# Performance work log

Hardware: AMD Instinct MI355X
Metric: run time of the kernel (lower is better)

The kernel has to match this reference:

```python
"""Hybrid macaron decoder layer with parallel head groups (Hymba-style integration).

Per layer (pre-RMSNorm everywhere, residual stream shared by all sub-layers):
  x = x + 1/2 * SwiGLU_1(RMSNorm(x))                          # macaron half-step FFN (before mixing)
  h = RMSNorm(x)
  z = h @ W_in   (one combined projection; columns partitioned among head groups)
     -> [u_A | v_A]                 : chunked causal spatial-gating MLP groups (mixer A)
     -> [c_q | c_kv | k_rope]        : multi-head latent attention groups (mixer B)
  y = concat(RMSNorm_g(A(u_A, v_A)), RMSNorm_h(B(c_q, c_kv, k_rope))) @ W_out
  x = x + y
  x = x + 1/2 * SwiGLU_2(RMSNorm(x))                          # macaron half-step FFN (after mixing)

Inputs:  x (BATCH, SEQ, D_MODEL) float32, positions (BATCH, SEQ) int32, per-layer weights
         stacked along a leading DEPTH axis.
Output:  (BATCH, SEQ, D_MODEL) float32.
"""
import jax, jax.numpy as jnp
from jax import lax

D_MODEL = 2048
BATCH = 16
SEQ = 2048
DEPTH = 1

MIX_WIDTH = D_MODEL
GMLP_WIDTH = MIX_WIDTH // 2
GMLP_GROUP_DIM = 128
GMLP_GROUPS = GMLP_WIDTH // GMLP_GROUP_DIM
GMLP_CHUNK = 128
V_HEAD_DIM = 128
MLA_HEADS = (MIX_WIDTH - GMLP_WIDTH) // V_HEAD_DIM
QK_NOPE_DIM = 128
QK_ROPE_DIM = 64
QK_HEAD_DIM = QK_NOPE_DIM + QK_ROPE_DIM
Q_LORA_RANK = 512
KV_LORA_RANK = 512
ROPE_THETA = 10000.0
ATTN_BLOCK = 128
IN_COLS = 2 * GMLP_WIDTH + Q_LORA_RANK + KV_LORA_RANK + QK_ROPE_DIM
D_FF = 5504
EPS = 1e-6


def rmsnorm(x, g):
    """RMS normalisation over the last axis, statistics in float32."""
    x32 = x.astype(jnp.float32)
    y = x32 * lax.rsqrt(jnp.mean(x32 * x32, axis=-1, keepdims=True) + EPS)
    return (y * g.astype(jnp.float32)).astype(x.dtype)


def swiglu(x, w_gate, w_up, w_down):
    return (jax.nn.silu(x @ w_gate) * (x @ w_up)) @ w_down


def rope_tables(positions):
    """positions (B,S) int32 -> cos, sin of shape (B,S,1,QK_ROPE_DIM//2), float32."""
    half = QK_ROPE_DIM // 2
    inv_freq = 1.0 / (ROPE_THETA ** (jnp.arange(half, dtype=jnp.float32) / half))
    ang = positions.astype(jnp.float32)[..., None] * inv_freq
    return jnp.cos(ang)[:, :, None, :], jnp.sin(ang)[:, :, None, :]


def apply_rope(x, cos, sin):
    """Half-split rotary on x (B,S,H,QK_ROPE_DIM)."""
    x1, x2 = jnp.split(x.astype(jnp.float32), 2, axis=-1)
    return jnp.concatenate([x1 * cos - x2 * sin, x2 * cos + x1 * sin], axis=-1).astype(x.dtype)


def gmlp_mixer(z, v_norm_g, w_s, b_s):
    """Chunked causal spatial gating: u * (tril(W_s) v + b) inside each 128-position chunk.
    z: (B,S,2*GMLP_WIDTH); w_s: (G,T,T); b_s: (G,T). Returns (B,S,GMLP_WIDTH)."""
    B, S, _ = z.shape
    z = jax.nn.gelu(z, approximate=False)
    u, v = jnp.split(z, 2, axis=-1)
    v = rmsnorm(v, v_norm_g)
    n_chunks = S // GMLP_CHUNK
    v = v.reshape(B, n_chunks, GMLP_CHUNK, GMLP_GROUPS, GMLP_GROUP_DIM)
    w_causal = jnp.tril(w_s)
    mixed = jnp.einsum('gts,bcsgd->bctgd', w_causal, v) + b_s.T[None, None, :, :, None]
    return u * mixed.reshape(B, S, GMLP_WIDTH)


def mla_mixer(c_q, c_kv, k_rope, cos, sin, q_norm_g, w_q_up, kv_norm_g, w_kv_up,
              q_head_g, k_head_g):
    """Multi-head latent attention with decoupled rotary key and per-head QK RMS-norm.
    c_q (B,S,Q_LORA_RANK), c_kv (B,S,KV_LORA_RANK), k_rope (B,S,QK_ROPE_DIM).
    Returns (B,S,MLA_HEADS,V_HEAD_DIM)."""
    B, S, _ = c_q.shape
    q = (rmsnorm(c_q, q_norm_g) @ w_q_up).reshape(B, S, MLA_HEADS, QK_HEAD_DIM)
    kv = (rmsnorm(c_kv, kv_norm_g) @ w_kv_up).reshape(B, S, MLA_HEADS, QK_NOPE_DIM + V_HEAD_DIM)
    k_nope, v = jnp.split(kv, [QK_NOPE_DIM], axis=-1)
    k_r = jnp.broadcast_to(k_rope[:, :, None, :], (B, S, MLA_HEADS, QK_ROPE_DIM))
    k = jnp.concatenate([k_nope, k_r], axis=-1)
    q = rmsnorm(q, q_head_g)
    k = rmsnorm(k, k_head_g)
    q = jnp.concatenate([q[..., :QK_NOPE_DIM], apply_rope(q[..., QK_NOPE_DIM:], cos, sin)], axis=-1)
    k = jnp.concatenate([k[..., :QK_NOPE_DIM], apply_rope(k[..., QK_NOPE_DIM:], cos, sin)], axis=-1)
    scale = QK_HEAD_DIM ** -0.5
    outs = []
    for i in range(S // ATTN_BLOCK):
        q_blk = q[:, i * ATTN_BLOCK:(i + 1) * ATTN_BLOCK]
        kv_len = (i + 1) * ATTN_BLOCK
        s = jnp.einsum('bqhd,bkhd->bhqk', q_blk, k[:, :kv_len]).astype(jnp.float32) * scale
        q_pos = i * ATTN_BLOCK + jnp.arange(ATTN_BLOCK)
        mask = q_pos[:, None] >= jnp.arange(kv_len)[None, :]
        s = jnp.where(mask[None, None], s, jnp.float32(-1e30))
        p = jax.nn.softmax(s, axis=-1).astype(v.dtype)
        outs.append(jnp.einsum('bhqk,bkhd->bqhd', p, v[:, :kv_len]))
    return jnp.concatenate(outs, axis=1)


def setup_inputs(seed: int = 0) -> dict:
    key = jax.random.key(seed)
    ks = jax.random.split(key, 32)
    f32 = jnp.float32

    def normal(k, shape, scale):
        return jax.random.normal(k, shape, f32) * scale

    def gain(k, shape):
        return 1.0 + 0.05 * jax.random.normal(k, shape, f32)

    L = DEPTH
    x = jax.random.normal(ks[0], (BATCH, SEQ, D_MODEL), f32)
    offsets = jax.random.randint(ks[1], (BATCH, 1), 0, 4096, dtype=jnp.int32)
    positions = (offsets + jnp.arange(SEQ, dtype=jnp.int32)[None, :]).astype(jnp.int32)
    return {
        "x": x,
        "positions": positions,
        "ffn1_norm_g": gain(ks[2], (L, D_MODEL)),
        "ffn1_w_gate": normal(ks[3], (L, D_MODEL, D_FF), D_MODEL ** -0.5),
        "ffn1_w_up": normal(ks[4], (L, D_MODEL, D_FF), D_MODEL ** -0.5),
        "ffn1_w_down": normal(ks[5], (L, D_FF, D_MODEL), D_FF ** -0.5),
        "mix_norm_g": gain(ks[6], (L, D_MODEL)),
        "w_in": normal(ks[7], (L, D_MODEL, IN_COLS), D_MODEL ** -0.5),
        "gmlp_v_norm_g": gain(ks[8], (L, GMLP_WIDTH)),
        "gmlp_w_s": normal(ks[9], (L, GMLP_GROUPS, GMLP_CHUNK, GMLP_CHUNK), 0.5 * GMLP_CHUNK ** -0.5),
        "gmlp_b_s": 1.0 + 0.1 * jax.random.normal(ks[10], (L, GMLP_GROUPS, GMLP_CHUNK), f32),
        "mla_q_norm_g": gain(ks[11], (L, Q_LORA_RANK)),
        "mla_w_q_up": normal(ks[12], (L, Q_LORA_RANK, MLA_HEADS * QK_HEAD_DIM), Q_LORA_RANK ** -0.5),
        "mla_kv_norm_g": gain(ks[13], (L, KV_LORA_RANK)),
        "mla_w_kv_up": normal(ks[14], (L, KV_LORA_RANK, MLA_HEADS * (QK_NOPE_DIM + V_HEAD_DIM)), KV_LORA_RANK ** -0.5),
        "mla_q_head_g": gain(ks[15], (L, QK_HEAD_DIM)),
        "mla_k_head_g": gain(ks[16], (L, QK_HEAD_DIM)),
        "gmlp_out_g": gain(ks[17], (L, GMLP_GROUPS, GMLP_GROUP_DIM)),
        "mla_out_g": gain(ks[18], (L, MLA_HEADS, V_HEAD_DIM)),
        "w_out": normal(ks[19], (L, MIX_WIDTH, D_MODEL), MIX_WIDTH ** -0.5),
        "ffn2_norm_g": gain(ks[20], (L, D_MODEL)),
        "ffn2_w_gate": normal(ks[21], (L, D_MODEL, D_FF), D_MODEL ** -0.5),
        "ffn2_w_up": normal(ks[22], (L, D_MODEL, D_FF), D_MODEL ** -0.5),
        "ffn2_w_down": normal(ks[23], (L, D_FF, D_MODEL), D_FF ** -0.5),
    }


def reference(x, positions, ffn1_norm_g, ffn1_w_gate, ffn1_w_up, ffn1_w_down, mix_norm_g, w_in,
              gmlp_v_norm_g, gmlp_w_s, gmlp_b_s, mla_q_norm_g, mla_w_q_up, mla_kv_norm_g,
              mla_w_kv_up, mla_q_head_g, mla_k_head_g, gmlp_out_g, mla_out_g, w_out,
              ffn2_norm_g, ffn2_w_gate, ffn2_w_up, ffn2_w_down):
    B, S, _ = x.shape
    cos, sin = rope_tables(positions)
    split_pts = [2 * GMLP_WIDTH, 2 * GMLP_WIDTH + Q_LORA_RANK,
                 2 * GMLP_WIDTH + Q_LORA_RANK + KV_LORA_RANK]
    for l in range(DEPTH):
        x = x + 0.5 * swiglu(rmsnorm(x, ffn1_norm_g[l]), ffn1_w_gate[l], ffn1_w_up[l], ffn1_w_down[l])
        h = rmsnorm(x, mix_norm_g[l])
        z = h @ w_in[l]
        z_a, c_q, c_kv, k_rope = jnp.split(z, split_pts, axis=-1)
        y_a = gmlp_mixer(z_a, gmlp_v_norm_g[l], gmlp_w_s[l], gmlp_b_s[l])
        y_a = rmsnorm(y_a.reshape(B, S, GMLP_GROUPS, GMLP_GROUP_DIM), gmlp_out_g[l])
        y_b = mla_mixer(c_q, c_kv, k_rope, cos, sin, mla_q_norm_g[l], mla_w_q_up[l],
                        mla_kv_norm_g[l], mla_w_kv_up[l], mla_q_head_g[l], mla_k_head_g[l])
        y_b = rmsnorm(y_b, mla_out_g[l])
        y = jnp.concatenate([y_a.reshape(B, S, GMLP_WIDTH), y_b.reshape(B, S, MLA_HEADS * V_HEAD_DIM)], axis=-1)
        x = x + y @ w_out[l]
        x = x + 0.5 * swiglu(rmsnorm(x, ffn2_norm_g[l]), ffn2_w_gate[l], ffn2_w_up[l], ffn2_w_down[l])
    return x
```

## Files before the change

### kernel.hip

```cpp
#include <hip/hip_runtime.h>
#include <hip/hip_cooperative_groups.h>
#include <cstdio>
#include <cstdint>
#include <cstddef>
namespace cg = cooperative_groups;

#ifndef MK_MULTI
#define MK_MULTI 0
#endif

constexpr int BATCH = 16, SEQ = 2048, DM = 2048, MTOK = BATCH * SEQ, DFF = 5504, NGU = 2 * DFF;
constexpr int ZLD = 3328;
constexpr int NH = 8, QKD = 192, VD = 128, QW = NH * QKD  ;
constexpr float EPS = 1e-6f;

namespace pg8 {
#define PG8_LAS __attribute__((address_space(3)))
typedef unsigned short bf16_t;
typedef short bf16x8 __attribute__((ext_vector_type(8)));
typedef float f32x4 __attribute__((ext_vector_type(4)));
typedef float f32x2 __attribute__((ext_vector_type(2)));
typedef unsigned u32x4 __attribute__((ext_vector_type(4)));
typedef unsigned u32x2 __attribute__((ext_vector_type(2)));
typedef __bf16 bf16x2_t __attribute__((ext_vector_type(2)));
// ... 106 lines not shown
#pragma unroll
    for (int i = 0; i < 2; ++i) { int R, C; stage_rc(tid * 16 + i * 8192, R, C); const int Rb = (R & ~31) + perm32(R & 31);
        voffA[i] = (unsigned)(R * g.lda + C) * 2u; voffB[i] = (unsigned)(Rb * g.ldb + C) * 2u; }
    const size_t kstep = (size_t)(BK * 2);
    const size_t hstepA = (size_t)HALF * g.lda * 2, hstepB = (size_t)HALF * g.ldb * 2;
    const size_t tstepA = 2 * hstepA, tstepB = 2 * hstepB;
    const unsigned ldsw = (unsigned)wid * 1024u;
    const int aoff = lds_byte(wr * 64 + fr, fq * 8), boff = lds_byte(wc * 32 + fr, fq * 8);
#define PG8_SA(b, h) (((b) * 2 + (h)) * HTB)
#define PG8_SB(b, h) ((4 + (b) * 2 + (h)) * HTB)
#define PG8_STAGE(bufoff, gbase, voff) do { _Pragma("unroll") for (int _i = 0; _i < 2; ++_i) \
        __builtin_amdgcn_global_load_lds((const unsigned*)((const char*)(gbase) + (voff)[_i]), (PG8_LAS unsigned*)(lds + (bufoff) + ldsw + _i * 8192), 16, 0, 0); } while (0)
#define PG8_LDA(dst, b, h) do { _Pragma("unroll") for (int m = 0; m < 4; ++m) _Pragma("unroll") for (int k = 0; k < 2; ++k) dst[m][k] = *(const PG8_LAS bf16x8*)(lds + PG8_SA(b, h) + aoff + m * 2048 + k * 1024); } while (0)
#define PG8_LDB(dst, b, h) do { _Pragma("unroll") for (int n = 0; n < 2; ++n) _Pragma("unroll") for (int k = 0; k < 2; ++k) dst[n][k] = *(const PG8_LAS bf16x8*)(lds + PG8_SB(b, h) + boff + n * 2048 + k * 1024); } while (0)
#define PG8_MMA(ai, bj, At, Bt) do { __builtin_amdgcn_s_setprio(1); _Pragma("unroll") for (int m = 0; m < 4; ++m) _Pragma("unroll") for (int n = 0; n < 2; ++n) _Pragma("unroll") for (int k = 0; k < 2; ++k) \
        acc[ai][bj][m][n] = __builtin_amdgcn_mfma_f32_16x16x32_bf16(Bt[n][k], At[m][k], acc[ai][bj][m][n], 0, 0, 0); __builtin_amdgcn_s_setprio(0); } while (0)
#define PG8_WAIT_V(n) asm volatile("s_waitcnt vmcnt(" #n ")" ::: "memory")
#define PG8_WAIT_L(n) asm volatile("s_waitcnt lgkmcnt(" #n ")" ::: "memory")
#define PG8_BAR __builtin_amdgcn_s_barrier()
#define PG8_SCHED __builtin_amdgcn_sched_barrier(0)
    Unit cur, nxt; int ui = 0;
    if (!S.next(0, cur)) return;
    f32x4 acc[2][2][4][2];
#pragma unroll
    for (int a = 0; a < 2; ++a)
#pragma unroll
        for (int b = 0; b < 2; ++b)
#pragma unroll
            for (int m = 0; m < 4; ++m)
#pragma unroll
                for (int n = 0; n < 2; ++n) acc[a][b][m][n] = (f32x4){0.f, 0.f, 0.f, 0.f};
    bf16x8 At[4][2], B0[2][2], B1[2][2];
    const char* cA = (const char*)g.A + (size_t)cur.pm * tstepA; const char* cB = (const char*)g.Bt + (size_t)cur.pn * tstepB;
    PG8_STAGE(PG8_SB(0, 0), cB, voffB); PG8_STAGE(PG8_SB(0, 1), cB + hstepB, voffB); PG8_STAGE(PG8_SA(0, 0), cA, voffA); PG8_STAGE(PG8_SA(0, 1), cA + hstepA, voffA);
    if (wr == 1) PG8_BAR;
    PG8_WAIT_V(2); PG8_BAR;
    PG8_STAGE(PG8_SB(1, 0), cB + kstep, voffB); PG8_STAGE(PG8_SA(1, 0), cA + kstep, voffA); PG8_STAGE(PG8_SB(1, 1), cB + hstepB + kstep, voffB);
    PG8_WAIT_V(6); PG8_BAR;
    for (;;) {
        const bool has_next = S.next(ui + 1, nxt);
        const char* nA = has_next ? (const char*)g.A + (size_t)nxt.pm * tstepA : cA; const char* nB = has_next ? (const char*)g.Bt + (size_t)nxt.pn * tstepB : cB;
        for (int t = 0; t < nt; t += 2) {
            const bool last = (t == nt - 2);
            const char* a1 = cA + (size_t)(t + 1) * kstep;
            const char* a2 = last ? nA : cA + (size_t)(t + 2) * kstep; const char* b2 = last ? nB : cB + (size_t)(t + 2) * kstep;
            const char* a3 = a2 + kstep; const char* b3 = b2 + kstep;
            PG8_LDB(B0, 0, 0); PG8_LDB(B1, 0, 1); PG8_SCHED; PG8_LDA(At, 0, 0); PG8_STAGE(PG8_SA(1, 1), a1 + hstepA, voffA);
            PG8_WAIT_V(8); PG8_WAIT_L(0); PG8_BAR; PG8_MMA(0, 0, At, B0); PG8_MMA(0, 1, At, B1); PG8_BAR; PG8_SCHED;
            PG8_LDA(At, 0, 1); PG8_STAGE(PG8_SB(0, 0), b2, voffB); PG8_STAGE(PG8_SB(0, 1), b2 + hstepB, voffB); PG8_STAGE(PG8_SA(0, 0), a2, voffA);
            PG8_WAIT_V(8); PG8_WAIT_L(0); PG8_BAR; PG8_MMA(1, 0, At, B0); PG8_MMA(1, 1, At, B1); PG8_BAR; PG8_SCHED;
            PG8_LDB(B0, 1, 0); PG8_LDB(B1, 1, 1); PG8_SCHED; PG8_LDA(At, 1, 0); PG8_STAGE(PG8_SA(0, 1), a2 + hstepA, voffA);
            PG8_WAIT_V(8); PG8_WAIT_L(0); PG8_BAR; PG8_MMA(0, 0, At, B0); PG8_MMA(0, 1, At, B1); PG8_BAR; PG8_SCHED;
            PG8_LDA(At, 1, 1); PG8_STAGE(PG8_SB(1, 0), b3, voffB); PG8_STAGE(PG8_SB(1, 1), b3 + hstepB, voffB); PG8_STAGE(PG8_SA(1, 0), a3, voffA);
            PG8_WAIT_V(8); PG8_WAIT_L(0); PG8_BAR; PG8_MMA(1, 0, At, B0); PG8_MMA(1, 1, At, B1); PG8_BAR; PG8_SCHED;
        }
        if (wr == 0) PG8_BAR;
        E(acc, cur, wr, wc, fr, fq);
        if (!has_next) break;
#pragma unroll
        for (int a = 0; a < 2; ++a)
#pragma unroll
            for (int b = 0; b < 2; ++b)
#pragma unroll
                for (int m = 0; m < 4; ++m)
#pragma unroll
                    for (int n = 0; n < 2; ++n) acc[a][b][m][n] = (f32x4){0.f, 0.f, 0.f, 0.f};
        cur = nxt; cA = nA; cB = nB; ++ui;
        if (wr == 1) PG8_BAR;
    }
    PG8_WAIT_V(0);
    PG8_BAR;
#undef PG8_SA
#undef PG8_SB
#undef PG8_STAGE
#undef PG8_LDA
#undef PG8_LDB
#undef PG8_MMA
#undef PG8_WAIT_V
#undef PG8_WAIT_L
#undef PG8_BAR
#undef PG8_SCHED
}
}

#define LAS __attribute__((address_space(3)))
typedef unsigned short bf16;
typedef float f32x4 __attribute__((ext_vector_type(4)));
typedef float f32x16 __attribute__((ext_vector_type(16)));
typedef short bf16x8 __attribute__((ext_vector_type(8)));
typedef unsigned u32x4 __attribute__((ext_vector_type(4)));
typedef unsigned u32x2 __attribute__((ext_vector_type(2)));
using pg8::cvt_pk_bf16;
__device__ __forceinline__ float bf_lo(unsigned u) { return __uint_as_float(u << 16); }
__device__ __forceinline__ float bf_hi(unsigned u) { return __uint_as_float(u & 0xffff0000u); }
__device__ __forceinline__ float wave_sum(float v) {
#pragma unroll
    for (int o = 1; o < 64; o <<= 1) v += __shfl_xor(v, o);
    return v;
}

constexpr size_t MiB = 1u << 20;
constexpr size_t WS_WGU1 = 2 * MiB, WS_WD1 = 46 * MiB, WS_WGU2 = 68 * MiB, WS_WD2 = 112 * MiB, WS_WIN = 134 * MiB, WS_WQ = 147 * MiB + MiB / 2, WS_WK = 149 * MiB, WS_WV = 150 * MiB, WS_WOUT = 151 * MiB;
constexpr size_t WS_BAR = 1 * MiB;
constexpr size_t WS_SS = 0;
constexpr size_t WS_XB2 = 632 * MiB;
constexpr size_t WS_XN = 160 * MiB;
constexpr size_t WS_Y = WS_XN;
constexpr size_t WS_H = 288 * MiB;
constexpr size_t WS_Z = 288 * MiB;
constexpr size_t WS_QRAW = 496 * MiB;
constexpr size_t WS_KRAW = 632 * MiB;
constexpr size_t WS_VT = 696 * MiB;
constexpr int VT_LD = MTOK + 64;
constexpr size_t WS_Q = 761 * MiB;
constexpr size_t WS_K = 857 * MiB;
constexpr size_t WS_END = 953 * MiB;
static_assert(WS_WGU1 + (size_t)NGU * DM * 2 <= WS_WD1 && WS_WD1 + (size_t)DM * DFF * 2 <= WS_WGU2 && WS_WGU2 + (size_t)NGU * DM * 2 <= WS_WD2 && WS_WD2 + (size_t)DM * DFF * 2 <= WS_WIN, "ws map 1");
static_assert(WS_WIN + (size_t)ZLD * DM * 2 <= WS_WQ && WS_WQ + (size_t)QW * 512 * 2 <= WS_WK && WS_WK + 1024 * 512 * 2 <= WS_WV && WS_WV + 1024 * 512 * 2 <= WS_WOUT && WS_WOUT + (size_t)DM * DM * 2 <= WS_XN, "ws map 2");
static_assert(WS_XN + (size_t)MTOK * DM * 2 <= WS_H && WS_H + (size_t)MTOK * DFF * 2 <= WS_KRAW && WS_Z + (size_t)MTOK * ZLD * 2 <= WS_QRAW && WS_QRAW + (size_t)MTOK * QW * 2 <= WS_KRAW, "ws map 3");
static_assert(WS_KRAW + (size_t)MTOK * 1024 * 2 <= WS_VT && WS_VT + (size_t)VT_LD * 1024 * 2 <= WS_Q && WS_Q + (size_t)MTOK * QW * 2 <= WS_K && WS_K + (size_t)MTOK * QW * 2 <= WS_END, "ws map 4");

__device__ __forceinline__ unsigned f2bf(float f) { unsigned u = __builtin_bit_cast(unsigned, f); return (u + 0x7fffu + ((u >> 16) & 1u)) >> 16; }
__device__ __forceinline__ unsigned pk2(float lo, float hi) { return f2bf(lo) | (f2bf(hi) << 16); }
__device__ __forceinline__ void transpose_item(const float* W, int N, bf16* dst  , int K, int k0, int n0, LAS float* scr, int lane, const float* gk  ) {
    float wv[32];
#pragma unroll
    for (int i = 0; i < 32; ++i) { const int kk = 2 * i + (lane >> 5); wv[i] = W[(size_t)(k0 + kk) * N + n0 + (lane & 31)]; }
    if (gk) {
#pragma unroll
        for (int i = 0; i < 32; ++i) wv[i] *= gk[k0 + 2 * i + (lane >> 5)];
    }
#pragma unroll
    for (int i = 0; i < 32; ++i) { const int kk = 2 * i + (lane >> 5); scr[kk * 33 + (lane & 31)] = wv[i]; }
    asm volatile("s_waitcnt lgkmcnt(0)" ::: "memory");
    const int c = lane & 7;
#pragma unroll
    for (int j = 0; j < 4; ++j) { const int n = (lane >> 3) + 8 * j; const LAS float* s = scr + (8 * c) * 33 + n;
        u32x4 o; o.x = pk2(s[0 * 33], s[1 * 33]); o.y = pk2(s[2 * 33], s[3 * 33]); o.z = pk2(s[4 * 33], s[5 * 33]); o.w = pk2(s[6 * 33], s[7 * 33]);
        *(u32x4*)(dst + (size_t)n * K + k0 + 8 * c) = o; }
    asm volatile("s_waitcnt lgkmcnt(0)" ::: "memory");
}
__device__ __forceinline__ void rms_row_to_bf16(const float* xrow, const float* g, bf16* orow, int lane) {
    const f32x4* xr = (const f32x4*)xrow + lane; const f32x4* gr = (const f32x4*)g + lane;
    f32x4 v[8]; float s = 0.f;
#pragma unroll
    for (int j = 0; j < 8; ++j) { v[j] = xr[64 * j]; s += (v[j].x * v[j].x + v[j].y * v[j].y) + (v[j].z * v[j].z + v[j].w * v[j].w); }
    const float r = 1.0f / sqrtf(wave_sum(s) * (1.0f / DM) + EPS);
    u32x2* o8 = (u32x2*)orow + lane;
#pragma unroll
    for (int j = 0; j < 8; ++j) { const f32x4 gg = gr[64 * j]; u32x2 w; w.x = cvt_pk_bf16(v[j].x * r * gg.x, v[j].y * r * gg.y); w.y = cvt_pk_bf16(v[j].z * r * gg.z, v[j].w * r * gg.w); o8[64 * j] = w; }
}

__device__ __forceinline__ void p0_weights(LAS unsigned char* lds, unsigned char* ws, const float* wg1, const float* wu1, const float* wd1, const float* wg2, const float* wu2, const float* wd2,
                                           const float* win, const float* wq, const float* wkv, const float* wout, const float* g_mix, const float* g_ffn2, const float* g_q, const float* g_kv, int gw, int NGW, int wave, int lane) {
    LAS float* scr = (LAS float*)(lds + wave * 8448);
    constexpr int I_F = (DM / 64) * (DFF / 32);
    constexpr int I_IN = (DM / 64) * (3136 / 32), I_Q = (512 / 64) * (QW / 32), I_KV = (512 / 64) * (2048 / 32), I_O = (DM / 64) * (DM / 32);
    constexpr int NITEMS = 6 * I_F + I_IN + I_Q + I_KV + I_O;
    for (int it = gw; it < NITEMS; it += NGW) {
        int r = it;
        if (r < 6 * I_F) {
            const int which = r / I_F; r -= which * I_F; const int ffn = which / 3, kind = which % 3;
            if (kind < 2) { const float* W = wg1; if (which == 1) W = wu1; if (which == 3) W = wg2; if (which == 4) W = wu2; bf16* D = (bf16*)(ws + (ffn ? WS_WGU2 : WS_WGU1));
                const int nblk = DFF / 32, kb = r / nblk, nb = r % nblk, n0 = nb * 32; const int drow = (n0 / 128) * 256 + (n0 % 128) + kind * 128;
                transpose_item(W, DFF, D + (size_t)drow * DM, DM, kb * 64, n0, scr, lane, ffn ? g_ffn2 : nullptr); }
            else { const float* W = wd1; if (ffn) W = wd2; bf16* D = (bf16*)(ws + (ffn ? WS_WD2 : WS_WD1));
                const int nblk = DM / 32, kb = r / nblk, nb = r % nblk, n0 = nb * 32;
                transpose_item(W, DM, D + (size_t)n0 * DFF, DFF, kb * 64, n0, scr, lane, nullptr); }
            continue;
        }
        r -= 6 * I_F;
        if (r < I_IN) { const int nblk = 3136 / 32, kb = r / nblk, nb = r % nblk, n0 = nb * 32; transpose_item(win, 3136, (bf16*)(ws + WS_WIN) + (size_t)n0 * DM, DM, kb * 64, n0, scr, lane, g_mix); continue; }
        r -= I_IN;
        if (r < I_Q) { const int nblk = QW / 32, kb = r / nblk, nb = r % nblk, n0 = nb * 32; transpose_item(wq, QW, (bf16*)(ws + WS_WQ) + (size_t)n0 * 512, 512, kb * 64, n0, scr, lane, g_q); continue; }
        r -= I_Q;
        if (r < I_KV) { const int nblk = 2048 / 32, kb = r / nblk, nb = r % nblk, n0 = nb * 32; const int h = n0 >> 8, c = n0 & 255;
            bf16* D = (c < 128) ? (bf16*)(ws + WS_WK) + (size_t)(h * 128 + c) * 512 : (bf16*)(ws + WS_WV) + (size_t)(h * 128 + c - 128) * 512;
            transpose_item(wkv, 2048, D, 512, kb * 64, n0, scr, lane, g_kv); continue; }
        r -= I_KV;
        { const int nblk = DM / 32, kb = r / nblk, nb = r % nblk, n0 = nb * 32; transpose_item(wout, DM, (bf16*)(ws + WS_WOUT) + (size_t)n0 * DM, DM, kb * 64, n0, scr, lane, nullptr); }
    }
    { float* ssz = (float*)(ws + WS_SS); for (int i = gw * 64 + lane; i < 5 * MTOK; i += NGW * 64) ssz[i] = 0.f; }
    { u32x4* z = (u32x4*)((bf16*)(ws + WS_WIN) + (size_t)3136 * DM); const int n16 = (ZLD - 3136) * DM * 2 / 16;
      for (int i = gw * 64 + lane; i < n16; i += NGW * 64) z[i] = (u32x4){0u, 0u, 0u, 0u}; }
}

__device__ __forceinline__ void znorm_seg16(bf16* p, const float* g, float invn, int lane, int nvec  ) {
    u32x4 a[2]; float s = 0.f;
#pragma unroll
    for (int j = 0; j < 2; ++j) if (j < nvec) { a[j] = *(const u32x4*)(p + j * 512 + lane * 8);
#pragma unroll
        for (int k = 0; k < 4; ++k) { const float lo = bf_lo(a[j][k]), hi = bf_hi(a[j][k]); s += lo * lo + hi * hi; } }
    const float r = 1.0f / sqrtf(wave_sum(s) * invn + EPS);
#pragma unroll
    for (int j = 0; j < 2; ++j) if (j < nvec) { const f32x4 g0 = *(const f32x4*)(g + j * 512 + lane * 8), g1 = *(const f32x4*)(g + j * 512 + lane * 8 + 4); u32x4 w;
        w.x = cvt_pk_bf16(bf_lo(a[j].x) * r * g0.x, bf_hi(a[j].x) * r * g0.y); w.y = cvt_pk_bf16(bf_lo(a[j].y) * r * g0.z, bf_hi(a[j].y) * r * g0.w);
        w.z = cvt_pk_bf16(bf_lo(a[j].z) * r * g1.x, bf_hi(a[j].z) * r * g1.y); w.w = cvt_pk_bf16(bf_lo(a[j].w) * r * g1.z, bf_hi(a[j].w) * r * g1.w);
        *(u32x4*)(p + j * 512 + lane * 8) = w; }
}

__device__ const double ROPE_REV[32] = {0.15915494309189535, 0.11934937021124886, 0.08949940160889101, 0.06711508300522726, 0.050329212104487035, 0.03774158471741977, 0.0283021958306234, 0.02122365276477766,
    0.015915494309189534, 0.011934937021124886, 0.008949940160889102, 0.006711508300522725, 0.005032921210448704, 0.003774158471741977, 0.00283021958306234, 0.0021223652764777662,
    0.0015915494309189536, 0.0011934937021124885, 0.0008949940160889102, 0.0006711508300522726, 0.0005032921210448703, 0.00037741584717419774, 0.00028302195830623395, 0.0002122365276477766,
    0.00015915494309189535, 0.00011934937021124886, 8.949940160889102e-05, 6.711508300522725e-05, 5.0329212104487035e-05, 3.774158471741978e-05, 2.8302195830623396e-05, 2.122365276477766e-05};
constexpr float QSCALE = 0.07216878364870322f * 1.4426950408889634f;
struct QKIn { u32x4 a0, a1; u32x2 r1, r2; };
__device__ __forceinline__ QKIn qk_load(const bf16* nope, const bf16* rope, int j) {
    QKIn q; q.a0 = *(const u32x4*)(nope + 16 * j); q.a1 = *(const u32x4*)(nope + 16 * j + 8); q.r1 = *(const u32x2*)(rope + 4 * j); q.r2 = *(const u32x2*)(rope + 32 + 4 * j); return q;
}
__device__ __forceinline__ void qk_finish(const QKIn& in, const float* g, bf16* dst, const float (&cs)[4], const float (&sn)[4], int j, float oscale) {
    const u32x4 a0 = in.a0, a1 = in.a1; const u32x2 r1 = in.r1, r2 = in.r2;
    float x[16], y1[4], y2[4];
#pragma unroll
    for (int k = 0; k < 4; ++k) { x[2 * k] = bf_lo(a0[k]); x[2 * k + 1] = bf_hi(a0[k]); x[8 + 2 * k] = bf_lo(a1[k]); x[8 + 2 * k + 1] = bf_hi(a1[k]); }
    y1[0] = bf_lo(r1.x); y1[1] = bf_hi(r1.x); y1[2] = bf_lo(r1.y); y1[3] = bf_hi(r1.y);
    y2[0] = bf_lo(r2.x); y2[1] = bf_hi(r2.x); y2[2] = bf_lo(r2.y); y2[3] = bf_hi(r2.y);
    float s = 0.f;
#pragma unroll
    for (int k = 0; k < 16; ++k) s += x[k] * x[k];
#pragma unroll
    for (int k = 0; k < 4; ++k) s += y1[k] * y1[k] + y2[k] * y2[k];
    s += __shfl_xor(s, 1); s += __shfl_xor(s, 2); s += __shfl_xor(s, 4);
    const float r = 1.0f / sqrtf(s * (1.0f / QKD) + EPS);
    const f32x4 g0 = *(const f32x4*)(g + 16 * j), g1 = *(const f32x4*)(g + 16 * j + 4), g2 = *(const f32x4*)(g + 16 * j + 8), g3 = *(const f32x4*)(g + 16 * j + 12);
    const f32x4 ga = *(const f32x4*)(g + 128 + 4 * j), gb = *(const f32x4*)(g + 160 + 4 * j);
    const float ro = r * oscale;
    u32x4 w0, w1;
    w0.x = cvt_pk_bf16(x[0] * ro * g0.x, x[1] * ro * g0.y); w0.y = cvt_pk_bf16(x[2] * ro * g0.z, x[3] * ro * g0.w); w0.z = cvt_pk_bf16(x[4] * ro * g1.x, x[5] * ro * g1.y); w0.w = cvt_pk_bf16(x[6] * ro * g1.z, x[7] * ro * g1.w);
    w1.x = cvt_pk_bf16(x[8] * ro * g2.x, x[9] * ro * g2.y); w1.y = cvt_pk_bf16(x[10] * ro * g2.z, x[11] * ro * g2.w); w1.z = cvt_pk_bf16(x[12] * ro * g3.x, x[13] * ro * g3.y); w1.w = cvt_pk_bf16(x[14] * ro * g3.z, x[15] * ro * g3.w);
    *(u32x4*)(dst + 16 * j) = w0; *(u32x4*)(dst + 16 * j + 8) = w1;
    float o1[4], o2[4];
#pragma unroll
    for (int k = 0; k < 4; ++k) { const float a = y1[k] * r * ga[k], b = y2[k] * r * gb[k]; o1[k] = (a * cs[k] - b * sn[k]) * oscale; o2[k] = (b * cs[k] + a * sn[k]) * oscale; }
    u32x2 v1, v2; v1.x = cvt_pk_bf16(o1[0], o1[1]); v1.y = cvt_pk_bf16(o1[2], o1[3]); v2.x = cvt_pk_bf16(o2[0], o2[1]); v2.y = cvt_pk_bf16(o2[2], o2[3]);
    *(u32x2*)(dst + 128 + 4 * j) = v1; *(u32x2*)(dst + 160 + 4 * j) = v2;
}
__device__ __forceinline__ void rope_cs(int pos, int j, float (&cs)[4], float (&sn)[4]) {
#pragma unroll
    for (int k = 0; k < 4; ++k) { const double rev = (double)pos * ROPE_REV[4 * j + k]; const float fr = (float)(rev - __builtin_floor(rev)); cs[k] = __builtin_amdgcn_cosf(fr); sn[k] = __builtin_amdgcn_sinf(fr); }
}
__device__ __forceinline__ void qk_token2(int t0, int t1, const int* positions, const bf16* Qraw, const bf16* Kraw, const bf16* Z, const float* qg, const float* kg, bf16* Q, bf16* K, int lane) {
    const int h = lane >> 3, j = lane & 7; const int p0 = positions[t0], p1 = positions[t1];
    const QKIn q0 = qk_load(Qraw + (size_t)t0 * QW + h * QKD, Qraw + (size_t)t0 * QW + h * QKD + 128, j), k0 = qk_load(Kraw + (size_t)t0 * 1024 + h * 128, Z + (size_t)t0 * ZLD + 3072, j);
    const QKIn q1 = qk_load(Qraw + (size_t)t1 * QW + h * QKD, Qraw + (size_t)t1 * QW + h * QKD + 128, j), k1 = qk_load(Kraw + (size_t)t1 * 1024 + h * 128, Z + (size_t)t1 * ZLD + 3072, j);
    float cs[4], sn[4];
    rope_cs(p0, j, cs, sn);
    qk_finish(q0, qg, Q + (size_t)t0 * QW + h * QKD, cs, sn, j, QSCALE); qk_finish(k0, kg, K + (size_t)t0 * QW + h * QKD, cs, sn, j, 1.0f);
    rope_cs(p1, j, cs, sn);
    qk_finish(q1, qg, Q + (size_t)t1 * QW + h * QKD, cs, sn, j, QSCALE); qk_finish(k1, kg, K + (size_t)t1 * QW + h * QKD, cs, sn, j, 1.0f);
}

namespace att {
constexpr int KP = 400, VP = 144, KBYTES = 64 * KP, VBYTES = 128 * VP, STAGE = KBYTES + VBYTES;
#define MFMA32(a, b, c) __builtin_amdgcn_mfma_f32_32x32x16_bf16((a), (b), (c), 0, 0, 0)
__device__ __forceinline__ void attn_unit(LAS unsigned char* lds, const bf16* Q, const bf16* K, const bf16* Vt, bf16* Y, const float* gout, int b, int h, int qb, const int tid) {
    const int lane = tid & 63, r32 = lane & 31, hi = lane >> 5; const int wid = __builtin_amdgcn_readfirstlane(tid >> 6);
    const int q0 = qb * 256, qrow = q0 + wid * 32 + r32;
    const size_t tok0 = (size_t)b * SEQ;
    bf16x8 qf[12];
    { const bf16* qp = Q + (tok0 + qrow) * QW + h * QKD + hi * 8;
#pragma unroll
      for (int dk = 0; dk < 12; ++dk) qf[dk] = *(const bf16x8*)(qp + dk * 16); }
    const bf16* ksrc = K + (tok0 + (tid >> 3)) * QW + h * QKD + (tid & 7) * 8;
    const unsigned kdst = (tid >> 3) * KP + (tid & 7) * 16;
    const bf16* vsrc = Vt + (size_t)(h * VD + (tid >> 2)) * VT_LD + tok0 + (tid & 3) * 8;
    const unsigned vdst = KBYTES + (tid >> 2) * VP + (tid & 3) * 16;
    const int NT = 4 * (qb + 1), my_last = 4 * qb + (wid >> 1);
    u32x4 kr[3], vr[2];
#pragma unroll
    for (int i = 0; i < 3; ++i) kr[i] = *(const u32x4*)(ksrc + i * 64);
#pragma unroll
    for (int i = 0; i < 2; ++i) vr[i] = *(const u32x4*)(vsrc + i * 32);
    __syncthreads();
#pragma unroll
    for (int i = 0; i < 3; ++i) *(LAS u32x4*)(lds + kdst + i * 128) = kr[i];
#pragma unroll
    for (int i = 0; i < 2; ++i) *(LAS u32x4*)(lds + vdst + i * 64) = vr[i];
    __syncthreads();
    const int pim = (r32 & 16) + ((r32 >> 2) & 1) * 8 + ((r32 >> 3) & 1) * 4 + (r32 & 3);
    const unsigned koff = pim * KP + hi * 16, voff = KBYTES + r32 * VP + hi * 16;
    f32x16 o[4];
#pragma unroll
    for (int d = 0; d < 4; ++d)
#pragma unroll
        for (int r = 0; r < 16; ++r) o[d][r] = 0.f;
    float m_run = -1e30f, l_run = 0.f;
    for (int t = 0; t < NT; ++t) {
        const unsigned bo = (t & 1) * STAGE;
        const bool more = (t + 1 < NT);
        if (more) {
#pragma unroll
            for (int i = 0; i < 3; ++i) kr[i] = *(const u32x4*)(ksrc + (size_t)(t + 1) * 64 * QW + i * 64);
#pragma unroll
            for (int i = 0; i < 2; ++i) vr[i] = *(const u32x4*)(vsrc + (t + 1) * 64 + i * 32);
        }
        if (t <= my_last) {
            f32x16 s0, s1;
#pragma unroll
            for (int r = 0; r < 16; ++r) { s0[r] = 0.f; s1[r] = 0.f; }
#pragma unroll
            for (int dk = 0; dk < 12; ++dk) {
                const bf16x8 k0 = *(const LAS bf16x8*)(lds + bo + koff + dk * 32), k1 = *(const LAS bf16x8*)(lds + bo + koff + 32 * KP + dk * 32);
                s0 = MFMA32(k0, qf[dk], s0); s1 = MFMA32(k1, qf[dk], s1);
            }
            if (t >= 4 * qb) {
                const int kb0 = 64 * t + 8 * hi;
#pragma unroll
                for (int r = 0; r < 16; ++r) { const int key = kb0 + 16 * (r >> 3) + (r & 7); if (key > qrow) s0[r] = -1e30f; if (key + 32 > qrow) s1[r] = -1e30f; }
            }
            float mx = s0[0];
#pragma unroll
            for (int r = 1; r < 16; ++r) mx = fmaxf(mx, s0[r]);
#pragma unroll
            for (int r = 0; r < 16; ++r) mx = fmaxf(mx, s1[r]);
            mx = fmaxf(mx, __shfl_xor(mx, 32));
            const float m_new = fmaxf(m_run, mx), alpha = __builtin_amdgcn_exp2f(m_run - m_new);
            m_run = m_new;
            float ls = 0.f;
#pragma unroll
            for (int r = 0; r < 16; ++r) { s0[r] = __builtin_amdgcn_exp2f(s0[r] - m_new); s1[r] = __builtin_amdgcn_exp2f(s1[r] - m_new); ls += s0[r] + s1[r]; }
            l_run = l_run * alpha + ls;
#pragma unroll
            for (int d = 0; d < 4; ++d)
#pragma unroll
                for (int r = 0; r < 16; ++r) o[d][r] *= alpha;
            u32x4 pw[4];
#pragma unroll
            for (int c = 0; c < 2; ++c) {
                pw[c] = (u32x4){cvt_pk_bf16(s0[8 * c], s0[8 * c + 1]), cvt_pk_bf16(s0[8 * c + 2], s0[8 * c + 3]), cvt_pk_bf16(s0[8 * c + 4], s0[8 * c + 5]), cvt_pk_bf16(s0[8 * c + 6], s0[8 * c + 7])};
                pw[2 + c] = (u32x4){cvt_pk_bf16(s1[8 * c], s1[8 * c + 1]), cvt_pk_bf16(s1[8 * c + 2], s1[8 * c + 3]), cvt_pk_bf16(s1[8 * c + 4], s1[8 * c + 5]), cvt_pk_bf16(s1[8 * c + 6], s1[8 * c + 7])};
            }
#pragma unroll
            for (int kc = 0; kc < 4; ++kc) {
                const bf16x8 pf = __builtin_bit_cast(bf16x8, pw[kc]);
// ... 11 lines not shown
        __syncthreads();
    }
    const float l = l_run + __shfl_xor(l_run, 32), inv = 1.0f / l;
    float ss = 0.f;
#pragma unroll
    for (int d = 0; d < 4; ++d)
#pragma unroll
        for (int r = 0; r < 16; ++r) { o[d][r] *= inv; ss += o[d][r] * o[d][r]; }
    ss += __shfl_xor(ss, 32);
    const float rn = 1.0f / sqrtf(ss * (1.0f / VD) + EPS);
    bf16* yp = Y + (tok0 + qrow) * DM + 1024 + h * VD + 4 * hi; const float* gp = gout + h * VD + 4 * hi;
#pragma unroll
    for (int d = 0; d < 4; ++d)
#pragma unroll
        for (int r4 = 0; r4 < 4; ++r4) { const f32x4 g = *(const f32x4*)(gp + 32 * d + 8 * r4); u32x2 w;
            w.x = cvt_pk_bf16(o[d][4 * r4] * rn * g.x, o[d][4 * r4 + 1] * rn * g.y); w.y = cvt_pk_bf16(o[d][4 * r4 + 2] * rn * g.z, o[d][4 * r4 + 3] * rn * g.w);
            *(u32x2*)(yp + 32 * d + 8 * r4) = w; }
}
}

namespace gm {
constexpr int WP = 272;
constexpr int WBYTES = 128 * WP;
__device__ __forceinline__ void gmlp_phase(LAS unsigned char* lds, const bf16* Z, const float* w_s, const float* b_s, const float* gout, const float* ssv, const float* gv, bf16* Y, int vcu, int G, const int tid) {
    const int lane = tid & 63, l16 = lane & 15, q4 = lane >> 4; const int wid = __builtin_amdgcn_readfirstlane(tid >> 6);
    int gcur = -1;
    u32x4 vreg[4]; float rvreg[4];
    if (vcu < 2048) { const int g = vcu & 7; const size_t tok0 = (size_t)(vcu >> 3) * 128;
#pragma unroll
        for (int i = 0; i < 4; ++i) { const int p = tid + 512 * i, s = p >> 4, seg = p & 15; vreg[i] = *(const u32x4*)(Z + (tok0 + s) * ZLD + 1024 + g * 128 + seg * 8); rvreg[i] = ssv[tok0 + s]; } }
    for (int un = vcu; un < 2048; un += G) {
        const int g = un & 7, bc = un >> 3;
        const size_t tok0 = (size_t)bc * 128;
        __syncthreads();
        if (g != gcur) {
            gcur = g;
#pragma unroll
            for (int i = 0; i < 8; ++i) { const int p = tid + 512 * i, t = p >> 5, s = (p & 31) * 4; const f32x4 w = *(const f32x4*)(w_s + (size_t)g * 16384 + t * 128 + s);
                u32x2 o; o.x = cvt_pk_bf16(s <= t ? w.x : 0.f, s + 1 <= t ? w.y : 0.f); o.y = cvt_pk_bf16(s + 2 <= t ? w.z : 0.f, s + 3 <= t ? w.w : 0.f);
                *(LAS u32x2*)(lds + t * WP + s * 2) = o; }
        }
#pragma unroll
        for (int i = 0; i < 4; ++i) { const int p = tid + 512 * i, s = p >> 4, seg = p & 15; const u32x4 v = vreg[i];
            const float rv = __builtin_amdgcn_rsqf(rvreg[i] * (1.0f / 1024.0f) + EPS); const f32x4 g0 = *(const f32x4*)(gv + g * 128 + seg * 8), g1 = *(const f32x4*)(gv + g * 128 + seg * 8 + 4);
            LAS unsigned short* dst = (LAS unsigned short*)(lds + WBYTES + (seg * 8) * WP + s * 2);
            const unsigned w0 = cvt_pk_bf16(bf_lo(v.x) * rv * g0.x, bf_hi(v.x) * rv * g0.y), w1 = cvt_pk_bf16(bf_lo(v.y) * rv * g0.z, bf_hi(v.y) * rv * g0.w);
            const unsigned w2 = cvt_pk_bf16(bf_lo(v.z) * rv * g1.x, bf_hi(v.z) * rv * g1.y), w3 = cvt_pk_bf16(bf_lo(v.w) * rv * g1.z, bf_hi(v.w) * rv * g1.w);
            dst[0 * (WP / 2)] = (unsigned short)(w0 & 0xffffu); dst[1 * (WP / 2)] = (unsigned short)(w0 >> 16); dst[2 * (WP / 2)] = (unsigned short)(w1 & 0xffffu); dst[3 * (WP / 2)] = (unsigned short)(w1 >> 16);
            dst[4 * (WP / 2)] = (unsigned short)(w2 & 0xffffu); dst[5 * (WP / 2)] = (unsigned short)(w2 >> 16); dst[6 * (WP / 2)] = (unsigned short)(w3 & 0xffffu); dst[7 * (WP / 2)] = (unsigned short)(w3 >> 16); }
        if (un + G < 2048) { const int gn = (un + G) & 7; const size_t tokn = (size_t)((un + G) >> 3) * 128;
#pragma unroll
            for (int i = 0; i < 4; ++i) { const int p = tid + 512 * i, s = p >> 4, seg = p & 15; vreg[i] = *(const u32x4*)(Z + (tokn + s) * ZLD + 1024 + gn * 128 + seg * 8); rvreg[i] = ssv[tokn + s]; } }
        const int tt = 16 * wid + l16; const float bs = b_s[g * 128 + tt];
        const bf16* up = Z + (tok0 + tt) * ZLD + g * 128 + 4 * q4;
        u32x2 ureg[8];
#pragma unroll
        for (int d = 0; d < 8; ++d) ureg[d] = *(const u32x2*)(up + 16 * d);
        __syncthreads();
        pg8::f32x4 acc[8];
#pragma unroll
        for (int d = 0; d < 8; ++d) acc[d] = (pg8::f32x4){0.f, 0.f, 0.f, 0.f};
        const int nsb = (wid >> 1) + 1;
        for (int sb = 0; sb < nsb; ++sb) {
            const bf16x8 wf = *(const LAS bf16x8*)(lds + (16 * wid + l16) * WP + sb * 64 + q4 * 16);
#pragma unroll
            for (int d = 0; d < 8; ++d) { const bf16x8 vf = *(const LAS bf16x8*)(lds + WBYTES + (16 * d + l16) * WP + sb * 64 + q4 * 16); acc[d] = __builtin_amdgcn_mfma_f32_16x16x32_bf16(vf, wf, acc[d], 0, 0, 0); }
        }
        const int t = tt;
        float ss = 0.f;
#pragma unroll
        for (int d = 0; d < 8; ++d) { const u32x2 uu = ureg[d];
            acc[d][0] = bf_lo(uu.x) * (acc[d][0] + bs); acc[d][1] = bf_hi(uu.x) * (acc[d][1] + bs); acc[d][2] = bf_lo(uu.y) * (acc[d][2] + bs); acc[d][3] = bf_hi(uu.y) * (acc[d][3] + bs);
            ss += (acc[d][0] * acc[d][0] + acc[d][1] * acc[d][1]) + (acc[d][2] * acc[d][2] + acc[d][3] * acc[d][3]); }
        ss += __shfl_xor(ss, 16); ss += __shfl_xor(ss, 32);
        const float rn = 1.0f / sqrtf(ss * (1.0f / 128.0f) + EPS);
        bf16* yp = Y + (tok0 + t) * DM + g * 128 + 4 * q4; const float* gp = gout + g * 128 + 4 * q4;
#pragma unroll
        for (int d = 0; d < 8; ++d) { const f32x4 gg = *(const f32x4*)(gp + 16 * d); u32x2 w; w.x = cvt_pk_bf16(acc[d][0] * rn * gg.x, acc[d][1] * rn * gg.y); w.y = cvt_pk_bf16(acc[d][2] * rn * gg.z, acc[d][3] * rn * gg.w);
            *(u32x2*)(yp + 16 * d) = w; }
    }
}
}

#define XB_TMO      128
#define XB_XCNT(j)  (256  + 64 * (j))
#define XB_XSUB(j)  (1280 + 64 * (j))
#define XB_XGEN(j)  (2304 + 64 * (j))
#define XB_TOP      3328
#define XB_TOPGEN   3392
#define XCD_BAR_WORDS 3456
#define XB_SPIN_CAP (1u << 18)

__device__ __forceinline__ unsigned xb_ld(unsigned* p)              { return __hip_atomic_load(p, __ATOMIC_RELAXED, __HIP_MEMORY_SCOPE_AGENT); }
__device__ __forceinline__ unsigned xb_add(unsigned* p, unsigned v) { return __hip_atomic_fetch_add(p, v, __ATOMIC_RELAXED, __HIP_MEMORY_SCOPE_AGENT); }
__device__ __forceinline__ unsigned xb_xcc_id() { return (unsigned)__builtin_amdgcn_s_getreg((3 << 11) | 20) & 0xFu; }
#define XB_SPIN(cond, bar) do { unsigned _sp = 0; while (cond) { __builtin_amdgcn_s_sleep(1); \
    if ((++_sp & 255u) == 0u) { if (xb_ld(&(bar)[XB_TMO])) break; if (_sp > XB_SPIN_CAP) { atomicAdd(&(bar)[XB_TMO], 1u); break; } } } } while (0)

struct XcdBarrier {
    unsigned* bar; unsigned x;
    volatile LAS unsigned* st;
};

__device__ __forceinline__ XcdBarrier xcd_barrier_post(unsigned* bar, volatile LAS unsigned* st) {
    XcdBarrier b; b.bar = bar; b.x = xb_xcc_id(); b.st = st;
    if (threadIdx.x == 0) (void)xb_add(&bar[XB_XCNT(b.x)], 1u);
    return b;
}
__device__ __forceinline__ void xcd_barrier_complete(unsigned* bar, unsigned x, unsigned& nloc, unsigned& nx) {
    const unsigned G = gridDim.x * gridDim.y * gridDim.z;
    unsigned sum, cnt, mine, sp = 0u;
    for (;;) {
        sum = 0u; cnt = 0u; mine = 0u;
#pragma unroll
        for (unsigned j = 0; j < 16; ++j) { const unsigned c = xb_ld(&bar[XB_XCNT(j)]); sum += c; cnt += (c > 0u) ? 1u : 0u; mine = (j == x) ? c : mine; }
        if (sum == G) break;
        __builtin_amdgcn_s_sleep(1);
        if ((++sp & 255u) == 0u) { if (xb_ld(&bar[XB_TMO])) break; if (sp > XB_SPIN_CAP) { atomicAdd(&bar[XB_TMO], 1u); break; } }
    }
    nloc = mine > 0u ? mine : 1u; nx = cnt > 0u ? cnt : 1u;
}

__device__ __forceinline__ void xcd_barrier(const XcdBarrier& b) {
    asm volatile("s_waitcnt vmcnt(0)" ::: "memory");
    __syncthreads();
    if (threadIdx.x == 0) {
        unsigned* bar = b.bar;
        __builtin_amdgcn_s_waitcnt(0);
        unsigned nloc = b.st[0], nx = b.st[1];
        if (nloc == 0u) { xcd_barrier_complete(bar, b.x, nloc, nx); b.st[0] = nloc; b.st[1] = nx; }
        const unsigned old = xb_add(&bar[XB_XSUB(b.x)], 1u);
        const unsigned gen = old / nloc;
        if (old + 1u == (gen + 1u) * nloc) {
            __builtin_amdgcn_fence(__ATOMIC_RELEASE, "agent");
            asm volatile("s_waitcnt vmcnt(0)" ::: "memory");
            const unsigned og = xb_add(&bar[XB_TOP], 1u);
            const unsigned tg = og / nx;
            if (og + 1u == (tg + 1u) * nx) xb_add(&bar[XB_TOPGEN], 1u);
            else XB_SPIN(xb_ld(&bar[XB_TOPGEN]) == tg, bar);
            __builtin_amdgcn_fence(__ATOMIC_ACQUIRE, "agent");
            xb_add(&bar[XB_XGEN(b.x)], 1u);
            asm volatile("s_waitcnt vmcnt(0)" ::: "memory");
        } else {
            XB_SPIN(xb_ld(&bar[XB_XGEN(b.x)]) == gen, bar);
            __builtin_amdgcn_fence(__ATOMIC_ACQUIRE, "agent");
            asm volatile("s_waitcnt vmcnt(0)" ::: "memory");
        }
    }
    __syncthreads();
}

constexpr int LDS_BYTES = 147456;
constexpr int NPHASE = 10;
#ifndef DUP_MASK
#define DUP_MASK 0
#endif
struct Args { const float* in[24]; float* out; unsigned char* ws; int ph_lo, ph_hi; };
static_assert(offsetof(Args, out) == 192 && offsetof(Args, ws) == 200, "kernarg offsets");

__global__ void __launch_bounds__(512, 2) fwd_megakernel(Args a) {
    extern __shared__ __attribute__((aligned(16))) unsigned char lds_raw[];
    LAS unsigned char* lds = (LAS unsigned char*)lds_raw;
    cg::grid_group grid = cg::this_grid();
    volatile LAS unsigned* MISC = (volatile LAS unsigned*)(lds + 131072 + 512);
    if (threadIdx.x < 4) MISC[threadIdx.x] = 0u;
    __syncthreads();
    const XcdBarrier bar = xcd_barrier_post((unsigned*)(a.ws + WS_BAR), MISC);
    const int G = gridDim.x, bx = blockIdx.x; const int vcu = (G % 8 == 0) ? (bx % 8) * (G / 8) + bx / 8 : bx;
    const int NGW = G * 8;
    for (int ph = a.ph_lo; ph < a.ph_hi; ++ph) {
    int rep = 0;
phase_again:
    int tid = threadIdx.x; asm volatile("" : "+v"(tid));
    const __attribute__((address_space(4))) char* kp = (const __attribute__((address_space(4))) char*)__builtin_amdgcn_kernarg_segment_ptr(); asm volatile("" : "+s"(kp));
#define KIN(i) (*(const float* const __attribute__((address_space(4)))*)(kp + 8 * (i)))
    unsigned char* ws = *(unsigned char* const __attribute__((address_space(4)))*)(kp + 200); float* out = *(float* const __attribute__((address_space(4)))*)(kp + 192);
    const int lane = tid & 63, wave = __builtin_amdgcn_readfirstlane(tid >> 6), gw = vcu * 8 + wave;
    bf16* XN = (bf16*)(ws + WS_XN); bf16* Yb = (bf16*)(ws + WS_Y); bf16* H = (bf16*)(ws + WS_H); bf16* Z = (bf16*)(ws + WS_Z);
    bf16* QRAW = (bf16*)(ws + WS_QRAW); bf16* KRAW = (bf16*)(ws + WS_KRAW); bf16* VT = (bf16*)(ws + WS_VT); bf16* Qb = (bf16*)(ws + WS_Q); bf16* Kb = (bf16*)(ws + WS_K);
        const bool is_gemm = (ph == 1 || ph == 2 || ph == 3 || ph == 4 || ph == 7 || ph == 8 || ph == 9);
        float* SS = (float*)(ws + WS_SS); bf16* XB1 = (bf16*)out;
        if (is_gemm) {
            const int nsub = (ph == 4) ? 3 : 1;
            for (int sub = 0; sub < nsub; ++sub) {
                pg8::Gemm g; pg8::Epi E; E.mode = 0; E.O = nullptr; E.ldc = 0; E.base = nullptr; E.base_bf = nullptr; E.out = nullptr; E.alpha = 0.f; E.rs = nullptr; E.rs_invn = 1.0f / DM; E.xb = nullptr; E.ss_out = nullptr;
                if (ph == 1) { g = pg8::Gemm{XN, (const bf16*)(ws + WS_WGU1), MTOK, NGU, DM, DM, DM}; E.mode = 2; E.O = H; E.ldc = DFF; }
                else if (ph == 8) { g = pg8::Gemm{(const bf16*)(ws + WS_XB2), (const bf16*)(ws + WS_WGU2), MTOK, NGU, DM, DM, DM}; E.mode = 2; E.O = H; E.ldc = DFF; E.rs = SS + MTOK; }
                else if (ph == 2) { g = pg8::Gemm{H, (const bf16*)(ws + WS_WD1), MTOK, DM, DFF, DFF, DFF}; E.mode = 3; E.base = KIN(0); E.ldc = DM; E.alpha = 0.5f; E.xb = XB1; E.ss_out = SS; }
                else if (ph == 9) { g = pg8::Gemm{H, (const bf16*)(ws + WS_WD2), MTOK, DM, DFF, DFF, DFF}; E.mode = 3; E.base_bf = (const bf16*)(ws + WS_XB2); E.out = out; E.ldc = DM; E.alpha = 0.5f; }
                else if (ph == 3) { g = pg8::Gemm{XB1, (const bf16*)(ws + WS_WIN), MTOK, ZLD, DM, DM, DM}; E.mode = 1; E.O = Z; E.ldc = ZLD; E.rs = SS; E.ss_out = SS + 2 * MTOK; }
                else if (ph == 7) { g = pg8::Gemm{Yb, (const bf16*)(ws + WS_WOUT), MTOK, DM, DM, DM, DM}; E.mode = 3; E.base_bf = XB1; E.ldc = DM; E.alpha = 1.0f; E.xb = (bf16*)(ws + WS_XB2); E.ss_out = SS + MTOK; }
                else if (sub == 0) { g = pg8::Gemm{Z + 2048, (const bf16*)(ws + WS_WQ), MTOK, QW, 512, ZLD, 512}; E.O = QRAW; E.ldc = QW; E.rs = SS + 3 * MTOK; E.rs_invn = 1.0f / 512.0f; }
                else if (sub == 1) { g = pg8::Gemm{Z + 2560, (const bf16*)(ws + WS_WK), MTOK, 1024, 512, ZLD, 512}; E.O = KRAW; E.ldc = 1024; E.rs = SS + 4 * MTOK; E.rs_invn = 1.0f / 512.0f; }
                else { g = pg8::Gemm{(const bf16*)(ws + WS_WV), Z + 2560, 1024, MTOK, 512, 512, ZLD}; E.mode = 4; E.O = VT; E.ldc = VT_LD; E.rs = SS + 4 * MTOK; E.rs_invn = 1.0f / 512.0f; }
                pg8::StaticOrder S; S.init(g.M, g.N, G, bx, (ph == 2 || ph == 7 || ph == 9) ? 4 : 8);
#ifndef NO_GEMM
                pg8::gemm_phase(lds, g, S, E, tid);
#endif
            }
#ifndef NO_GM
            if (ph == 4) gm::gmlp_phase(lds, Z, KIN(9), KIN(10), KIN(17), SS + 2 * MTOK, KIN(8), Yb, vcu, G, tid);
#endif
        } else if (ph == 0) {
            p0_weights(lds, ws, KIN(3), KIN(4), KIN(5), KIN(21), KIN(22), KIN(23), KIN(7), KIN(12), KIN(14), KIN(19), KIN(6), KIN(20), KIN(11), KIN(13), gw, NGW, wave, lane);
            for (int m = gw; m < MTOK; m += NGW) rms_row_to_bf16(KIN(0) + (size_t)m * DM, KIN(2), XN + (size_t)m * DM, lane);
        } else if (ph == 5) {
            for (int m = gw; m < MTOK; m += 2 * NGW) qk_token2(m, (m + NGW < MTOK) ? m + NGW : m, (const int*)KIN(1), QRAW, KRAW, Z, KIN(15), KIN(16), Qb, Kb, lane);
        } else if (ph == 6) {
            for (int v = vcu; v < 256; v += G) { const int bh = v >> 1, s0 = (v & 1) * 2;
#pragma unroll 1
                for (int i = 0; i < 4; ++i) { const int qb = (i == 0) ? 7 - s0 : (i == 1) ? s0 : (i == 2) ? 6 - s0 : s0 + 1;
#ifndef NO_ATT
                    att::attn_unit(lds, Qb, Kb, VT, Yb, KIN(18), bh >> 3, bh & 7, qb, tid);
#endif
                } }
        }
        if (ph + 1 < a.ph_hi) { if (ph == 0) grid.sync(); else xcd_barrier(bar); }
#if DUP_MASK
        if (((DUP_MASK >> ph) & 1) && rep == 0) { rep = 1; if (ph + 1 >= a.ph_hi) grid.sync(); goto phase_again; }
#endif
    }
}

extern "C" void kernel_launch(void* const* d_in, const int* in_sizes, int n_in, void* d_out, int out_size, void* d_ws, size_t ws_size, hipStream_t stream) {
    static int grid = 0;
    if (grid == 0) {
        if (n_in != 24 || out_size != MTOK * DM || ws_size < WS_END) { fprintf(stderr, "kernel_launch: unexpected problem (n_in %d, out %d, ws %zu); nothing launched\n", n_in, out_size, ws_size); grid = -1; return; }
        int dev = 0, cus = 0, per_cu = 0;
        if (hipGetDevice(&dev) != hipSuccess || hipDeviceGetAttribute(&cus, hipDeviceAttributeMultiprocessorCount, dev) != hipSuccess) { grid = -1; return; }
        if (hipFuncSetAttribute((const void*)fwd_megakernel, hipFuncAttributeMaxDynamicSharedMemorySize, LDS_BYTES) != hipSuccess) { fprintf(stderr, "kernel_launch: hipFuncSetAttribute failed\n"); grid = -1; return; }
        if (hipOccupancyMaxActiveBlocksPerMultiprocessor(&per_cu, (const void*)fwd_megakernel, 512, LDS_BYTES) != hipSuccess || per_cu < 1) { fprintf(stderr, "kernel_launch: occupancy query says %d\n", per_cu); per_cu = 1; }
        (void)hipGetLastError();
        grid = cus * per_cu;
        if (grid % 8 != 0 || grid > 2048) grid = cus;
    }
    if (grid < 0) return;
    if (hipMemsetAsync((char*)d_ws + WS_BAR, 0, XCD_BAR_WORDS * 4, stream) != hipSuccess) { fprintf(stderr, "kernel_launch: memset of the barrier words failed\n"); return; }
    Args a{};
    for (int i = 0; i < 24; ++i) a.in[i] = (const float*)d_in[i];
    a.out = (float*)d_out; a.ws = (unsigned char*)d_ws;
#if MK_MULTI
    for (int ph = 0; ph < NPHASE; ++ph) { a.ph_lo = ph; a.ph_hi = ph + 1; hipLaunchKernelGGL(fwd_megakernel, dim3(grid), dim3(512), LDS_BYTES, stream, a); }
#else
    a.ph_lo = 0; a.ph_hi = NPHASE;
    void* args[] = {&a};
    hipError_t e = hipLaunchCooperativeKernel((const void*)fwd_megakernel, dim3(grid), dim3(512), args, LDS_BYTES, stream);
    if (e != hipSuccess) fprintf(stderr, "kernel_launch: cooperative launch failed: %s (grid %d)\n", hipGetErrorString(e), grid);
#endif
}
```

Baseline: 5.242 ms.

## Defer weight transposes into GEMM phase tail slack to overlap with compute

Phase 0 now converts only the weights needed for the first GEMMs (the FFN1 gate/up, FFN2 gate/up and W_in). The remaining transposes (down projections, Wq, Wkv, Wout) move into phases 1, 3 and 8, where work-groups left idle by the uneven tile count of the GEMM do them. This shortens the serial preprocessing phase by hiding weight conversion behind GEMM tail imbalance. It risks lengthening those GEMM phases when there is no tail slack (rem==0), since then all work-groups do the transposes after the GEMM.

Measured after the change: 5.189 ms (median of 2 runs). No clear change (-1.0%).

```diff
diff --git a/kernel.hip b/kernel.hip
--- a/kernel.hip
+++ b/kernel.hip
@@ -282,13 +282,13 @@
 }
 
 __device__ __forceinline__ void p0_weights(LAS unsigned char* lds, unsigned char* ws, const float* wg1, const float* wu1, const float* wd1, const float* wg2, const float* wu2, const float* wd2,
-                                           const float* win, const float* wq, const float* wkv, const float* wout, const float* g_mix, const float* g_ffn2, const float* g_q, const float* g_kv, int gw, int NGW, int wave, int lane) {
+                                           const float* win, const float* wq, const float* wkv, const float* wout, const float* g_mix, const float* g_ffn2, const float* g_q, const float* g_kv, int gw, int NGW, int wave, int lane,
+                                           int lo1, int hi1, int lo2, int hi2, int lo3, int hi3  ) {
     LAS float* scr = (LAS float*)(lds + wave * 8448);
-    constexpr int I_F = (DM / 64) * (DFF / 32);
-    constexpr int I_IN = (DM / 64) * (3136 / 32), I_Q = (512 / 64) * (QW / 32), I_KV = (512 / 64) * (2048 / 32), I_O = (DM / 64) * (DM / 32);
-    constexpr int NITEMS = 6 * I_F + I_IN + I_Q + I_KV + I_O;
-    for (int it = gw; it < NITEMS; it += NGW) {
-        int r = it;
+    constexpr int I_F = (DM / 64) * (DFF / 32), I_IN = (DM / 64) * (3136 / 32), I_Q = (512 / 64) * (QW / 32), I_KV = (512 / 64) * (2048 / 32);
+    const int n1 = hi1 - lo1, n2 = hi2 - lo2, n3 = hi3 - lo3;
+    for (int it = gw; it < n1 + n2 + n3; it += NGW) {
+        int r = (it < n1) ? lo1 + it : (it < n1 + n2) ? lo2 + (it - n1) : lo3 + (it - n1 - n2);
         if (r < 6 * I_F) {
             const int which = r / I_F; r -= which * I_F; const int ffn = which / 3, kind = which % 3;
             if (kind < 2) { const float* W = wg1; if (which == 1) W = wu1; if (which == 3) W = wg2; if (which == 4) W = wu2; bf16* D = (bf16*)(ws + (ffn ? WS_WGU2 : WS_WGU1));
@@ -310,6 +310,9 @@
         r -= I_KV;
         { const int nblk = DM / 32, kb = r / nblk, nb = r % nblk, n0 = nb * 32; transpose_item(wout, DM, (bf16*)(ws + WS_WOUT) + (size_t)n0 * DM, DM, kb * 64, n0, scr, lane, nullptr); }
     }
+}
+
+__device__ __forceinline__ void p0_zero(unsigned char* ws, int gw, int NGW, int lane) {
     { float* ssz = (float*)(ws + WS_SS); for (int i = gw * 64 + lane; i < 5 * MTOK; i += NGW * 64) ssz[i] = 0.f; }
     { u32x4* z = (u32x4*)((bf16*)(ws + WS_WIN) + (size_t)3136 * DM); const int n16 = (ZLD - 3136) * DM * 2 / 16;
       for (int i = gw * 64 + lane; i < n16; i += NGW * 64) z[i] = (u32x4){0u, 0u, 0u, 0u}; }
@@ -627,6 +630,7 @@
 
 constexpr int LDS_BYTES = 147456;
 constexpr int NPHASE = 10;
+constexpr int I_F = (DM / 64) * (DFF / 32), I_IN = (DM / 64) * (3136 / 32), I_Q = (512 / 64) * (QW / 32), I_KV = (512 / 64) * (2048 / 32), I_O = (DM / 64) * (DM / 32);
 #ifndef DUP_MASK
 #define DUP_MASK 0
 #endif
@@ -673,11 +677,24 @@
                 pg8::gemm_phase(lds, g, S, E, tid);
 #endif
             }
+            if (ph == 1 || ph == 3 || ph == 8) {
+                const int nwg_ = (MTOK / 256) * ((ph == 3 ? ZLD : NGU) / 256), rem = nwg_ % G;
+                if (rem != 0 && bx >= rem) { const int gwi = (bx - rem) * 8 + wave, ngwi = (G - rem) * 8;
+                    const int lo = (ph == 1) ? 2 * I_F : (ph == 8) ? 5 * I_F : 6 * I_F + I_IN, hi = (ph == 1) ? 3 * I_F : (ph == 8) ? 6 * I_F : 6 * I_F + I_IN + I_Q + I_KV + I_O;
+                    p0_weights(lds, ws, KIN(3), KIN(4), KIN(5), KIN(21), KIN(22), KIN(23), KIN(7), KIN(12), KIN(14), KIN(19), KIN(6), KIN(20), KIN(11), KIN(13), gwi, ngwi, wave, lane, lo, hi, 0, 0, 0, 0); }
+                else if (rem == 0 && ph != 3) {
+                    const int lo = (ph == 1) ? 2 * I_F : 5 * I_F, hi = lo + I_F;
+                    p0_weights(lds, ws, KIN(3), KIN(4), KIN(5), KIN(21), KIN(22), KIN(23), KIN(7), KIN(12), KIN(14), KIN(19), KIN(6), KIN(20), KIN(11), KIN(13), gw, NGW, wave, lane, lo, hi, 0, 0, 0, 0); }
+                else if (rem == 0) { const int lo = 6 * I_F + I_IN, hi = lo + I_Q + I_KV + I_O;
+                    p0_weights(lds, ws, KIN(3), KIN(4), KIN(5), KIN(21), KIN(22), KIN(23), KIN(7), KIN(12), KIN(14), KIN(19), KIN(6), KIN(20), KIN(11), KIN(13), gw, NGW, wave, lane, lo, hi, 0, 0, 0, 0); }
+            }
 #ifndef NO_GM
             if (ph == 4) gm::gmlp_phase(lds, Z, KIN(9), KIN(10), KIN(17), SS + 2 * MTOK, KIN(8), Yb, vcu, G, tid);
 #endif
         } else if (ph == 0) {
-            p0_weights(lds, ws, KIN(3), KIN(4), KIN(5), KIN(21), KIN(22), KIN(23), KIN(7), KIN(12), KIN(14), KIN(19), KIN(6), KIN(20), KIN(11), KIN(13), gw, NGW, wave, lane);
+            p0_weights(lds, ws, KIN(3), KIN(4), KIN(5), KIN(21), KIN(22), KIN(23), KIN(7), KIN(12), KIN(14), KIN(19), KIN(6), KIN(20), KIN(11), KIN(13), gw, NGW, wave, lane,
+                       0, 2 * I_F, 3 * I_F, 5 * I_F, 6 * I_F, 6 * I_F + I_IN);
+            p0_zero(ws, gw, NGW, lane);
             for (int m = gw; m < MTOK; m += NGW) rms_row_to_bf16(KIN(0) + (size_t)m * DM, KIN(2), XN + (size_t)m * DM, lane);
         } else if (ph == 5) {
             for (int m = gw; m < MTOK; m += 2 * NGW) qk_token2(m, (m + NGW < MTOK) ? m + NGW : m, (const int*)KIN(1), QRAW, KRAW, Z, KIN(15), KIN(16), Qb, Kb, lane);
```
